# Kernel tuning notes

Hardware: AMD Instinct MI355X
Metric: run time of the kernel (lower is better)

## Reference

```python
import math
import jax, jax.numpy as jnp
from jax import lax


D_MODEL = 1024
BATCH = 8
SEQ = 2048
DEPTH = 1
DEC_BATCH = 128
DEC_SEQ = 4
PAST_LEN = 16384

D_SSM = D_MODEL
SSM_HEAD_DIM = 64
SSM_HEADS = D_SSM // SSM_HEAD_DIM
SSM_GROUPS = 2
SSM_STATE = 128
SSM_CONV = 4
SSM_CHUNK = 128
D_XBC = D_SSM + 2 * SSM_GROUPS * SSM_STATE
D_POOL = D_MODEL
POOL_WINDOWS = (2, 4, 8, 16)
POOL_GROUPS = len(POOL_WINDOWS)
POOL_GROUP_DIM = D_POOL // POOL_GROUPS
POOL_HIST = max(POOL_WINDOWS) - 1
D_MIX = D_SSM + D_POOL
D_IN_PROJ = D_SSM + D_XBC + SSM_HEADS + D_POOL
N_MEM = 256
MEM_HEADS = 4
MEM_HEAD_DIM = D_MODEL // MEM_HEADS
D_FF = 2816
FFN_CONV = 3
EPS = 1e-6


def rmsnorm(x, g):
    xf = x.astype(jnp.float32)
    y = xf * lax.rsqrt(jnp.mean(xf * xf, axis=-1, keepdims=True) + EPS)
    return (y * g.astype(jnp.float32)).astype(x.dtype)


def gated_group_rmsnorm(y, z, g):
    shp = y.shape
    t = (y * jax.nn.silu(z)).astype(jnp.float32).reshape(shp[:-1] + (SSM_GROUPS, shp[-1] // SSM_GROUPS))
    t = t * lax.rsqrt(jnp.mean(t * t, axis=-1, keepdims=True) + EPS)
    return (t.reshape(shp) * g.astype(jnp.float32)).astype(y.dtype)


def causal_dwconv(prev, x, w, b):
    width = w.shape[0]
    seqlen = x.shape[1]
    ext = jnp.concatenate([prev, x], axis=1)
    y = b + sum(ext[:, k:k + seqlen] * w[k] for k in range(width))
    return y, ext[:, ext.shape[1] - (width - 1):]


def ssd_chunked(x, dt, a, b_in, c_in, h0):
    bsz, seqlen, n_heads, hd = x.shape
    n_groups, n_state = b_in.shape[2], b_in.shape[3]
    rep = n_heads // n_groups
    q = min(SSM_CHUNK, seqlen)
    nc = -(-seqlen // q)
    pad = nc * q - seqlen
    f32 = jnp.float32

    def chunked(t):
        t = jnp.pad(t.astype(f32), [(0, 0), (0, pad)] + [(0, 0)] * (t.ndim - 2))
        return t.reshape((bsz, nc, q) + t.shape[2:])

    xdt = chunked(x * dt[..., None]).reshape(bsz, nc, q, n_groups, rep, hd)
    da = chunked(dt * a).reshape(bsz, nc, q, n_groups, rep)
    bc = chunked(b_in)
    cc = chunked(c_in)
    acs = jnp.cumsum(da, axis=2)
    seg = acs[:, :, :, None] - acs[:, :, None, :]
    causal = jnp.tril(jnp.ones((q, q), dtype=bool))[None, None, :, :, None, None]
    decay = jnp.where(causal, jnp.exp(jnp.where(causal, seg, 0.0)), 0.0)
    cb = jnp.einsum('bclgn,bcsgn->bclsg', cc, bc)
    y_diag = jnp.einsum('bclsg,bclsgr,bcsgrp->bclgrp', cb, decay, xdt)
    decay_end = jnp.exp(acs[:, :, -1:] - acs)
    chunk_states = jnp.einsum('bcsgn,bcsgr,bcsgrp->bcgrpn', bc, decay_end, xdt)
    chunk_decay = jnp.exp(acs[:, :, -1])

    def step(h, inp):
        s, dcy = inp
        return h * dcy[..., None, None] + s, h

    h_init = h0.astype(f32).reshape(bsz, n_groups, rep, hd, n_state)
    h_final, h_prev = lax.scan(step, h_init, (jnp.moveaxis(chunk_states, 1, 0), jnp.moveaxis(chunk_decay, 1, 0)))
    h_prev = jnp.moveaxis(h_prev, 0, 1)
    y_off = jnp.einsum('bclgn,bcgrpn,bclgr->bclgrp', cc, h_prev, jnp.exp(acs))
    y = (y_diag + y_off).reshape(bsz, nc * q, n_heads, hd)[:, :seqlen]
    return y.astype(x.dtype), h_final.reshape(bsz, n_heads, hd, n_state).astype(h0.dtype)


def multiscale_pool(prev, v, start):
    seqlen = v.shape[1]
    ext = jnp.concatenate([prev, v], axis=1)
    cs = jnp.pad(jnp.cumsum(ext.astype(jnp.float32), axis=1), [(0, 0), (1, 0), (0, 0)])
    pos = start + jnp.arange(seqlen)
    e = POOL_HIST + 1
    outs = []
    for gi, w in enumerate(POOL_WINDOWS):
        lo, hi = gi * POOL_GROUP_DIM, (gi + 1) * POOL_GROUP_DIM
        win = cs[:, e:e + seqlen, lo:hi] - cs[:, e - w:e - w + seqlen, lo:hi]
        cnt = jnp.minimum(pos + 1, w).astype(jnp.float32)[None, :, None]
        outs.append(win / cnt)
    pooled = jnp.concatenate(outs, axis=-1) - v.astype(jnp.float32)
    return pooled.astype(v.dtype), ext[:, ext.shape[1] - POOL_HIST:]


def memory_kv(mem, norm_memkv, w_mk, w_mv):
    bsz = mem.shape[0]
    hm = rmsnorm(mem, norm_memkv)
    k = (hm @ w_mk).reshape(bsz, N_MEM, MEM_HEADS, MEM_HEAD_DIM)
    v = (hm @ w_mv).reshape(bsz, N_MEM, MEM_HEADS, MEM_HEAD_DIM)
    return k, v


def hybrid_layer(x, mem_k, mem_v, ssm_h, conv_buf, pool_buf, ffn_buf, start,
                 norm_mix, w_in, ssm_conv_w, ssm_conv_b, ssm_dt_bias, ssm_a_log, ssm_d, ssm_norm,
                 w_pool, pool_scale, w_out, norm_mem, w_mq, w_mo,
                 norm_ffn, w_up, ffn_conv_w, ffn_conv_b, w_down):
    bsz, seqlen, _ = x.shape
    f32 = jnp.float32
    h = rmsnorm(x, norm_mix)
    proj = h @ w_in
    z, xbc, dt_raw, v_pool = jnp.split(proj, [D_SSM, D_SSM + D_XBC, D_SSM + D_XBC + SSM_HEADS], axis=-1)
    xbc, conv_new = causal_dwconv(conv_buf, xbc, ssm_conv_w, ssm_conv_b)
    xbc = jax.nn.silu(xbc)
    xs, b_ssm, c_ssm = jnp.split(xbc, [D_SSM, D_SSM + SSM_GROUPS * SSM_STATE], axis=-1)
    xs = xs.reshape(bsz, seqlen, SSM_HEADS, SSM_HEAD_DIM)
    dt = jax.nn.softplus((dt_raw + ssm_dt_bias).astype(f32))
    a = -jnp.exp(ssm_a_log.astype(f32))
    y, ssm_new = ssd_chunked(xs, dt, a,
                             b_ssm.reshape(bsz, seqlen, SSM_GROUPS, SSM_STATE),
                             c_ssm.reshape(bsz, seqlen, SSM_GROUPS, SSM_STATE), ssm_h)
    y = y + xs * ssm_d[:, None]
    y = gated_group_rmsnorm(y.reshape(bsz, seqlen, D_SSM), z, ssm_norm)
    pooled, pool_new = multiscale_pool(pool_buf, v_pool, start)
    pooled = jnp.einsum('blgc,gcd->blgd', pooled.reshape(bsz, seqlen, POOL_GROUPS, POOL_GROUP_DIM), w_pool)
    pooled = pooled.reshape(bsz, seqlen, D_POOL) * pool_scale
    x = x + jnp.concatenate([y, pooled], axis=-1) @ w_out
    h = rmsnorm(x, norm_mem)
    qm = (h @ w_mq).reshape(bsz, seqlen, MEM_HEADS, MEM_HEAD_DIM)
    s = jnp.einsum('blhd,bmhd->bhlm', qm, mem_k).astype(f32) * (MEM_HEAD_DIM ** -0.5)
    pr = jax.nn.softmax(s, axis=-1).astype(x.dtype)
    o = jnp.einsum('bhlm,bmhd->blhd', pr, mem_v).reshape(bsz, seqlen, D_MODEL)
    x = x + o @ w_mo
    h = rmsnorm(x, norm_ffn)
    u = h @ w_up
    u, ffn_new = causal_dwconv(ffn_buf, u, ffn_conv_w, ffn_conv_b)
    g, val = jnp.split(u, [D_FF], axis=-1)
    x = x + (jax.nn.silu(g) * val) @ w_down
    return x, ssm_new, conv_new, pool_new, ffn_new


def setup_inputs(seed: int = 0) -> dict:
    key = jax.random.key(seed)
    ks = iter(jax.random.split(key, 48))
    f32 = jnp.float32

    def nrm(shape, scale):
        return jax.random.normal(next(ks), shape, f32) * scale

    def gain(shape):
        return 1.0 + nrm(shape, 0.02)

    dt0 = jnp.exp(jax.random.uniform(next(ks), (DEPTH, SSM_HEADS), f32)
                  * (math.log(0.1) - math.log(0.001)) + math.log(0.001))
    dt_bias = dt0 + jnp.log(-jnp.expm1(-dt0))
    a_log = jnp.log(jax.random.uniform(next(ks), (DEPTH, SSM_HEADS), f32, 1.0, 16.0))
    return {
        'x_prompt': nrm((BATCH, SEQ, D_MODEL), 1.0),
        'x_sample': nrm((DEC_BATCH, DEC_SEQ, D_MODEL), 1.0),
        'mem_prompt': nrm((BATCH, N_MEM, D_MODEL), 1.0),
        'state_ssm': nrm((DEPTH, DEC_BATCH, SSM_HEADS, SSM_HEAD_DIM, SSM_STATE), 0.1),
        'state_ssm_conv': nrm((DEPTH, DEC_BATCH, SSM_CONV - 1, D_XBC), 1.0),
        'state_pool': nrm((DEPTH, DEC_BATCH, POOL_HIST, D_POOL), 1.0),
        'state_ffn_conv': nrm((DEPTH, DEC_BATCH, FFN_CONV - 1, 2 * D_FF), 1.0),
        'cache_mem_k': nrm((DEPTH, DEC_BATCH, N_MEM, MEM_HEADS, MEM_HEAD_DIM), 1.0),
        'cache_mem_v': nrm((DEPTH, DEC_BATCH, N_MEM, MEM_HEADS, MEM_HEAD_DIM), 1.0),
        'norm_mix': gain((DEPTH, D_MODEL)),
        'w_in': nrm((DEPTH, D_MODEL, D_IN_PROJ), D_MODEL ** -0.5),
        'ssm_conv_w': nrm((DEPTH, SSM_CONV, D_XBC), 0.5),
        'ssm_conv_b': nrm((DEPTH, D_XBC), 0.02),
        'ssm_dt_bias': dt_bias,
        'ssm_a_log': a_log,
        'ssm_d': 1.0 + nrm((DEPTH, SSM_HEADS), 0.1),
        'ssm_norm': gain((DEPTH, D_SSM)),
        'w_pool': nrm((DEPTH, POOL_GROUPS, POOL_GROUP_DIM, POOL_GROUP_DIM), POOL_GROUP_DIM ** -0.5),
        'pool_scale': 1.0 + nrm((DEPTH, D_POOL), 0.1),
        'w_out': nrm((DEPTH, D_MIX, D_MODEL), D_MIX ** -0.5),
        'norm_mem': gain((DEPTH, D_MODEL)),
        'norm_memkv': gain((DEPTH, D_MODEL)),
        'w_mq': nrm((DEPTH, D_MODEL, D_MODEL), D_MODEL ** -0.5),
        'w_mk': nrm((DEPTH, D_MODEL, D_MODEL), D_MODEL ** -0.5),
        'w_mv': nrm((DEPTH, D_MODEL, D_MODEL), D_MODEL ** -0.5),
        'w_mo': nrm((DEPTH, D_MODEL, D_MODEL), D_MODEL ** -0.5),
        'norm_ffn': gain((DEPTH, D_MODEL)),
        'w_up': nrm((DEPTH, D_MODEL, 2 * D_FF), D_MODEL ** -0.5),
        'ffn_conv_w': nrm((DEPTH, FFN_CONV, 2 * D_FF), 0.5),
        'ffn_conv_b': nrm((DEPTH, 2 * D_FF), 0.02),
        'w_down': nrm((DEPTH, D_FF, D_MODEL), D_FF ** -0.5),
        'final_norm': gain((D_MODEL,)),
    }


def reference(x_prompt, x_sample, mem_prompt, state_ssm, state_ssm_conv, state_pool, state_ffn_conv,
              cache_mem_k, cache_mem_v,
              norm_mix, w_in, ssm_conv_w, ssm_conv_b, ssm_dt_bias, ssm_a_log, ssm_d, ssm_norm,
              w_pool, pool_scale, w_out, norm_mem, norm_memkv, w_mq, w_mk, w_mv, w_mo,
              norm_ffn, w_up, ffn_conv_w, ffn_conv_b, w_down, final_norm):
    layer_params = [norm_mix, w_in, ssm_conv_w, ssm_conv_b, ssm_dt_bias, ssm_a_log, ssm_d, ssm_norm,
                    w_pool, pool_scale, w_out, norm_mem, w_mq, w_mo,
# ... rest of the reference not shown
```

## Files before the change

kernel.hip:

```cpp
#include <hip/hip_runtime.h>
#include <hip/hip_cooperative_groups.h>
#include <cstdio>
namespace cg = cooperative_groups;

typedef unsigned short bf16_t;
typedef short bf16x8 __attribute__((ext_vector_type(8)));
typedef short s16x4 __attribute__((ext_vector_type(4)));
typedef float f32x4 __attribute__((ext_vector_type(4)));
typedef unsigned u32x4 __attribute__((ext_vector_type(4)));
typedef unsigned u32x2 __attribute__((ext_vector_type(2)));
#define LDSB __attribute__((address_space(3)))

constexpr int TP = 16384, TS = 512, TT = TP + TS;
constexpr int NTHR = 512;
constexpr int LDS_BYTES = 139264 + 256;
constexpr float EPS = 1e-6f;
#ifndef PHASE_MASK
#define PHASE_MASK 0xFFFF
#endif
#ifndef REPEAT_MASK
#define REPEAT_MASK 0
#endif
#ifndef PROBE3
#define PROBE3 0
// ... 9 lines not shown
constexpr size_t O_CONVP = O_SSMS + (size_t)128 * 16 * 64 * 128;
constexpr size_t O_CONVS = O_CONVP + (size_t)8 * 3 * 1536;
constexpr size_t O_POOLP = O_CONVS + (size_t)128 * 3 * 1536;
constexpr size_t O_POOLS = O_POOLP + (size_t)8 * 15 * 1024;
constexpr size_t O_FFNP = O_POOLS + (size_t)128 * 15 * 1024;
constexpr size_t O_FFNS = O_FFNP + (size_t)8 * 2 * 5632;
constexpr size_t O_MK = O_FFNS + (size_t)128 * 2 * 5632;
constexpr size_t O_MV = O_MK + (size_t)8 * 256 * 1024;

constexpr size_t W_WIN = 0;
constexpr size_t W_WPOOL = W_WIN + (size_t)3584 * 1024 * 2;
constexpr size_t W_WOUT = W_WPOOL + (size_t)4 * 256 * 256 * 2;
constexpr size_t W_WMQ = W_WOUT + (size_t)1024 * 2048 * 2;
constexpr size_t W_WMK = W_WMQ + (size_t)1024 * 1024 * 2;
constexpr size_t W_WMV = W_WMK + (size_t)1024 * 1024 * 2;
constexpr size_t W_WMO = W_WMV + (size_t)1024 * 1024 * 2;
constexpr size_t W_WUP = W_WMO + (size_t)1024 * 1024 * 2;
constexpr size_t W_WDOWN = W_WUP + (size_t)5632 * 1024 * 2;
constexpr size_t W_H = W_WDOWN + (size_t)1024 * 2816 * 2;
constexpr size_t W_HM = W_H + (size_t)TT * 1024 * 2;
constexpr size_t W_KB = W_HM + (size_t)2048 * 1024 * 2;
constexpr size_t W_VT = W_KB + (size_t)2048 * 1024 * 2;
constexpr size_t W_DT = W_VT + (size_t)2048 * 1024 * 2;
constexpr size_t W_XRES = W_DT + (size_t)TT * 16 * 4;
constexpr size_t W_ARENA = W_XRES + (size_t)TT * 1024 * 4;
constexpr size_t W_Z = W_ARENA;
constexpr size_t W_PROJ2 = W_Z + (size_t)TT * 1024 * 2;
constexpr size_t W_XACT = W_PROJ2 + (size_t)TT * 2560 * 2;
constexpr size_t W_POOLED = W_XACT + (size_t)TT * 1536 * 2;
constexpr size_t W_Y = W_POOLED + (size_t)TT * 1024 * 2;
constexpr size_t W_MIX = W_Y + (size_t)TT * 1024 * 2;
constexpr size_t W_END_A = W_MIX + (size_t)TT * 2048 * 2;
constexpr size_t W_Q = W_PROJ2;
constexpr size_t W_P = W_Q + (size_t)TT * 1024 * 2;
constexpr size_t W_O = W_P + (size_t)TP * 1024 * 2;
constexpr size_t W_U = W_ARENA;
constexpr size_t W_ACT = W_U + (size_t)TT * 5632 * 2;
constexpr size_t W_END_C = W_ACT + (size_t)TT * 2816 * 2;
constexpr size_t W_BAR = W_END_A;
constexpr size_t W_SS1 = W_BAR + 16384;
constexpr size_t W_SS2 = W_SS1 + (size_t)TT * 4;
constexpr size_t W_SS3 = W_SS2 + (size_t)TT * 4;
constexpr size_t W_WLO = W_SS3 + (size_t)TT * 4;
constexpr size_t W_TOTAL = W_WLO + (size_t)1024 * 1024 * 2;
static_assert(W_O + (size_t)TT * 1024 * 2 <= W_POOLED, "era B overflow");
static_assert(W_END_C <= W_END_A, "era C overflow");

struct Params {
    const float *x_prompt, *x_sample, *mem_prompt, *state_ssm, *state_conv, *state_pool, *state_ffn, *cache_k, *cache_v;
    const float *norm_mix, *w_in, *conv_w, *conv_b, *dt_bias, *a_log, *ssm_d, *ssm_norm, *w_pool, *pool_scale, *w_out;
    const float *norm_mem, *norm_memkv, *w_mq, *w_mk, *w_mv, *w_mo, *norm_ffn, *w_up, *ffn_w, *ffn_b, *w_down, *final_norm;
    float* out;
    char* ws;
    int ph_lo, ph_hi;
};

typedef const __attribute__((address_space(4))) Params* PP;

__device__ __forceinline__ unsigned pk2(float lo, float hi) { unsigned r; asm("v_cvt_pk_bf16_f32 %0, %1, %2" : "=v"(r) : "v"(lo), "v"(hi)); return r; }
__device__ __forceinline__ bf16_t f2bf(float f) { return (bf16_t)(pk2(f, 0.f) & 0xffffu); }
__device__ __forceinline__ float bf2f(bf16_t b) { return __uint_as_float(((unsigned)b) << 16); }
__device__ __forceinline__ float bflo(unsigned u) { return __uint_as_float(u << 16); }
__device__ __forceinline__ float bfhi(unsigned u) { return __uint_as_float(u & 0xffff0000u); }
__device__ __forceinline__ void unpack8(u32x4 v, float (&f)[8]) {
    f[0] = bflo(v.x); f[1] = bfhi(v.x); f[2] = bflo(v.y); f[3] = bfhi(v.y); f[4] = bflo(v.z); f[5] = bfhi(v.z); f[6] = bflo(v.w); f[7] = bfhi(v.w);
}
__device__ __forceinline__ u32x4 pack8(const float (&f)[8]) { u32x4 r; r.x = pk2(f[0], f[1]); r.y = pk2(f[2], f[3]); r.z = pk2(f[4], f[5]); r.w = pk2(f[6], f[7]); return r; }
__device__ __forceinline__ float wave_sum(float v) {
#pragma unroll
    for (int o = 1; o < 64; o <<= 1) v += __shfl_xor(v, o);
    return v;
}
__device__ __forceinline__ float wave_max(float v) {
#pragma unroll
    for (int o = 1; o < 64; o <<= 1) v = fmaxf(v, __shfl_xor(v, o));
    return v;
}
__device__ __forceinline__ float silu_f(float x) { return x / (1.0f + __expf(-x)); }

constexpr int HTB = 128 * 64 * 2;
__device__ __forceinline__ int lds_byte(int r, int c) { const int st = (r >> 4) * 2 + (c >> 5), rr = r & 15, cc = c & 31, ob = rr * 64 + cc * 2; return st * 1024 + (ob ^ (((ob >> 9) & 1) << 5)); }
__device__ __forceinline__ void stage_rc(int b, int& R, int& C) { const int st = b / 1024, sb = b % 1024, swz = sb ^ (((sb >> 9) & 1) << 5); R = (st >> 1) * 16 + swz / 64; C = (st & 1) * 32 + (swz % 64) / 2; }

enum { E_PROJ = 0, E_MEMKV, E_POOL, E_OUT, E_Q, E_QK, E_PV, E_MO, E_UP, E_DOWN, E_FOLD };

template <int EK>
__device__ __forceinline__ float epi_apply(PP P, int row, int col, f32x4 v) {
    char* ws = P->ws;
    if constexpr (EK == E_PROJ) {
        u32x2 o; o.x = pk2(v[0], v[1]); o.y = pk2(v[2], v[3]);
        if (col < 1024) *(u32x2*)((bf16_t*)(ws + W_Z) + (size_t)row * 1024 + col) = o;
        else *(u32x2*)((bf16_t*)(ws + W_PROJ2) + (size_t)row * 2560 + (col - 1024)) = o;
    } else if constexpr (EK == E_MEMKV) {
        if (col < 1024) {
            *(f32x4*)(P->out + O_MK + (size_t)row * 1024 + col) = v;
            u32x2 o; o.x = pk2(v[0], v[1]); o.y = pk2(v[2], v[3]);
            *(u32x2*)((bf16_t*)(ws + W_KB) + (size_t)row * 1024 + col) = o;
        } else {
            const int c = col - 1024;
            *(f32x4*)(P->out + O_MV + (size_t)row * 1024 + c) = v;
            const int b = row >> 8, m = row & 255, hh = c >> 8, d = c & 255;
            bf16_t* vt = (bf16_t*)(ws + W_VT) + ((size_t)(b * 4 + hh) * 256 + d) * 256 + m;
#pragma unroll
            for (int j = 0; j < 4; ++j) vt[j * 256] = f2bf(v[j]);
        }
    } else if constexpr (EK == E_POOL) {
        const f32x4 sc = *(const f32x4*)(P->pool_scale + col);
        u32x2 o; o.x = pk2(v[0] * sc[0], v[1] * sc[1]); o.y = pk2(v[2] * sc[2], v[3] * sc[3]);
        *(u32x2*)((bf16_t*)(ws + W_MIX) + (size_t)row * 2048 + 1024 + col) = o;
    } else if constexpr (EK == E_OUT) {
        const float* xin = row < TP ? P->x_prompt + (size_t)row * 1024 : P->x_sample + (size_t)(row - TP) * 1024;
        const f32x4 x = *(const f32x4*)(xin + col) + v;
        u32x2 o; o.x = pk2(x[0], x[1]); o.y = pk2(x[2], x[3]);
        *(u32x2*)((bf16_t*)(ws + W_H) + (size_t)row * 1024 + col) = o;
        return (x[0] * x[0] + x[1] * x[1]) + (x[2] * x[2] + x[3] * x[3]);
    } else if constexpr (EK == E_Q) {
        u32x2 o; o.x = pk2(v[0], v[1]); o.y = pk2(v[2], v[3]);
        *(u32x2*)((bf16_t*)(ws + W_Q) + (size_t)row * 1024 + col) = o;
    } else if constexpr (EK == E_PV) {
        u32x2 o; o.x = pk2(v[0], v[1]); o.y = pk2(v[2], v[3]);
        *(u32x2*)((bf16_t*)(ws + W_O) + (size_t)row * 1024 + col) = o;
    } else if constexpr (EK == E_MO || EK == E_DOWN) {
        u32x2* hp = (u32x2*)((bf16_t*)(ws + W_H) + (size_t)row * 1024 + col);
        const u32x2 hv = *hp;
        const f32x4 x = (f32x4){bflo(hv.x), bfhi(hv.x), bflo(hv.y), bfhi(hv.y)} + v;
        u32x2 o; o.x = pk2(x[0], x[1]); o.y = pk2(x[2], x[3]);
        *hp = o;
        return (x[0] * x[0] + x[1] * x[1]) + (x[2] * x[2] + x[3] * x[3]);
    } else if constexpr (EK == E_UP) {
        u32x2 o; o.x = pk2(v[0], v[1]); o.y = pk2(v[2], v[3]);
        *(u32x2*)((bf16_t*)(ws + W_U) + (size_t)row * 5632 + col) = o;
    }
    return 0.f;
}
template <int EK>
__device__ __forceinline__ float epi_rowscale(PP P, int row) {
    if constexpr (EK == E_Q) return rsqrtf(((const float*)(P->ws + W_SS1))[row] * (1.0f / 1024.0f) + EPS) * 0.0625f;
    else if constexpr (EK == E_UP) return rsqrtf(((const float*)(P->ws + W_SS2))[row] * (1.0f / 1024.0f) + EPS);
    else return 1.0f;
}
__device__ __forceinline__ float epi_apply_rt(PP P, int ekind, int row, int col, f32x4 v) {
    switch (ekind) {
    case E_FOLD: { u32x2 o; o.x = pk2(v[0], v[1]); o.y = pk2(v[2], v[3]); *(u32x2*)((bf16_t*)(P->ws + W_WOUT) + (size_t)row * 2048 + 1024 + col) = o; return 0.f; }
    case E_OUT: return epi_apply<E_OUT>(P, row, col, v);
    case E_Q: return epi_apply<E_Q>(P, row, col, v * epi_rowscale<E_Q>(P, row));
    case E_MO: return epi_apply<E_MO>(P, row, col, v);
    default: return epi_apply<E_DOWN>(P, row, col, v);
    }
}
template <int EK>
__device__ __forceinline__ void epi_loop(PP P, const f32x4 (&acc)[2][2][4][2], int rbase, int cbase, int fq) {
    if constexpr (EK == E_PROJ || EK == E_UP) {
        const int cb8 = cbase + 4 * fq;
#pragma unroll
        for (int ai = 0; ai < 2; ++ai)
#pragma unroll
            for (int m = 0; m < 4; ++m) {
                const int row = rbase + ai * 128 + m * 16;
                const float rs = epi_rowscale<EK>(P, row);
#pragma unroll
                for (int bj = 0; bj < 2; ++bj) {
                    const f32x4 v0 = acc[ai][bj][m][0] * rs, v1 = acc[ai][bj][m][1] * rs;
                    u32x4 o; o.x = pk2(v0[0], v0[1]); o.y = pk2(v0[2], v0[3]); o.z = pk2(v1[0], v1[1]); o.w = pk2(v1[2], v1[3]);
                    const int col = cb8 + bj * 128;
                    if constexpr (EK == E_UP) *(u32x4*)((bf16_t*)(P->ws + W_U) + (size_t)row * 5632 + col) = o;
                    else { if (col < 1024) *(u32x4*)((bf16_t*)(P->ws + W_Z) + (size_t)row * 1024 + col) = o;
                           else *(u32x4*)((bf16_t*)(P->ws + W_PROJ2) + (size_t)row * 2560 + (col - 1024)) = o; }
                }
            }
        return;
    }
#pragma unroll
    for (int ai = 0; ai < 2; ++ai)
#pragma unroll
        for (int m = 0; m < 4; ++m) {
            const int row = rbase + ai * 128 + m * 16;
            const float rs = epi_rowscale<EK>(P, row);
            float ss = 0.f;
#pragma unroll
            for (int bj = 0; bj < 2; ++bj)
#pragma unroll
                for (int n = 0; n < 2; ++n) {
                    if constexpr (EK == E_Q || EK == E_UP) ss += epi_apply<EK>(P, row, cbase + bj * 128 + n * 16, acc[ai][bj][m][n] * rs);
                    else ss += epi_apply<EK>(P, row, cbase + bj * 128 + n * 16, acc[ai][bj][m][n]);
                }
            if constexpr (EK == E_OUT || EK == E_MO || EK == E_DOWN) {
                ss += __shfl_xor(ss, 16); ss += __shfl_xor(ss, 32);
                if (fq == 0) unsafeAtomicAdd((float*)(P->ws + (EK == E_OUT ? W_SS1 : EK == E_MO ? W_SS2 : W_SS3)) + row, ss);
            }
        }
}

struct PhaseCfg { const char* A; const char* B; int lda, ldb, K, nbig, nsmall, ncol64, ekind; };
__device__ __forceinline__ PhaseCfg phase_cfg(PP P, int gp) {
    const char* ws = P->ws; PhaseCfg c;
    switch (gp) {
    case 1:  c.A = ws + W_H;      c.B = ws + W_WIN;   c.lda = 1024; c.ldb = 1024; c.K = 1024; c.nbig = 66 * 14 + 64; c.nsmall = 512; c.ncol64 = 16; c.ekind = E_PROJ; break;
    case 3:  c.A = ws + W_POOLED; c.B = ws + W_WPOOL; c.lda = 1024; c.ldb = 256;  c.K = 256;  c.nbig = 256; c.nsmall = 256; c.ncol64 = 16; c.ekind = E_POOL; break;
    case 5:  c.A = ws + W_MIX;    c.B = ws + W_WOUT;  c.lda = 2048; c.ldb = 2048; c.K = 2048; c.nbig = 256; c.nsmall = 256; c.ncol64 = 16; c.ekind = E_OUT; break;
    case 7:  c.A = ws + W_H;      c.B = ws + W_WMQ;   c.lda = 1024; c.ldb = 1024; c.K = 1024; c.nbig = 256; c.nsmall = 256; c.ncol64 = 16; c.ekind = E_Q; break;
    case 8:  c.A = ws + W_Q;      c.B = ws + W_KB;    c.lda = 1024; c.ldb = 1024; c.K = 256;  c.nbig = 256; c.nsmall = 0;   c.ncol64 = 16; c.ekind = E_QK; break;
    case 9:  c.A = ws + W_P;      c.B = ws + W_VT;    c.lda = 1024; c.ldb = 256;  c.K = 256;  c.nbig = 256; c.nsmall = 0;   c.ncol64 = 16; c.ekind = E_PV; break;
    case 10: c.A = ws + W_O;      c.B = ws + W_WMO;   c.lda = 1024; c.ldb = 1024; c.K = 1024; c.nbig = 256; c.nsmall = 256; c.ncol64 = 16; c.ekind = E_MO; break;
    case 12: c.A = ws + W_H;      c.B = ws + W_WUP;   c.lda = 1024; c.ldb = 1024; c.K = 1024; c.nbig = 66 * 22; c.nsmall = 0; c.ncol64 = 88; c.ekind = E_UP; break;
    default: c.A = ws + W_ACT;    c.B = ws + W_WDOWN; c.lda = 2816; c.ldb = 2816; c.K = 2816; c.nbig = 256; c.nsmall = 256; c.ncol64 = 16; c.ekind = E_DOWN; break;
    }
    return c;
}
struct UnitD { const char* A; const char* B; int row0, col0, ekind; };
__device__ __forceinline__ void map_unit(int L, int nM, int nN, int& pm, int& pn) {
    const int nwg = nM * nN, q = nwg >> 3, r = nwg & 7, xcd = L & 7, off = L >> 3;
    const int wgid = (xcd < r ? xcd * (q + 1) : r * (q + 1) + (xcd - r) * q) + off;
    const int nig = 8 * nN, gid = wgid / nig, fm = gid * 8, gsz = (nM - fm) < 8 ? (nM - fm) : 8;
    const int w = wgid - gid * nig;
    pm = fm + w % gsz; pn = w / gsz;
}
__device__ __forceinline__ UnitD unit_decode(PP P, const PhaseCfg& c, int gp, int L) {
    UnitD d; d.ekind = c.ekind;
    int pm, pn;
    switch (gp) {
    case 1:
        if (L < 924) { map_unit(L, 66, 14, pm, pn); d.A = c.A + (size_t)pm * 256 * 2048; d.B = c.B + (size_t)pn * 256 * 2048; }
        else { map_unit(L - 924, 8, 8, pm, pn); d.A = P->ws + W_HM + (size_t)pm * 256 * 2048; d.B = P->ws + W_WMK + (size_t)pn * 256 * 2048; d.ekind = E_MEMKV; }
        break;
    case 3: map_unit(L, 64, 4, pm, pn); d.A = c.A + (size_t)pm * 256 * 2048 + pn * 512; d.B = c.B + (size_t)pn * 131072; break;
    case 8: map_unit(L, 64, 4, pm, pn); d.A = c.A + (size_t)pm * 256 * 2048 + pn * 512; d.B = c.B + (size_t)(pm >> 3) * 256 * 2048 + pn * 512; break;
    case 9: map_unit(L, 64, 4, pm, pn); d.A = c.A + (size_t)pm * 256 * 2048 + pn * 512; d.B = c.B + (size_t)((pm >> 3) * 4 + pn) * 131072; break;
    case 12: map_unit(L, 66, 22, pm, pn); d.A = c.A + (size_t)pm * 256 * 2048; d.B = c.B + (size_t)pn * 256 * 2048; break;
    default: map_unit(L, 64, 4, pm, pn); d.A = c.A + (size_t)pm * 256 * c.lda * 2; d.B = c.B + (size_t)pn * 256 * c.ldb * 2; break;
    }
    d.row0 = pm * 256; d.col0 = pn * 256;
    return d;
}

__device__ __forceinline__ void gemm_phase(PP P, int gp, char* shm_g, int lb, int blk, int nblk, const int tid) {
    LDSB unsigned char* lds = (LDSB unsigned char*)shm_g;
    const int wid = __builtin_amdgcn_readfirstlane(tid >> 6), lane = tid & 63, wr = wid >> 2, wc = wid & 3, fr = lane & 15, fq = lane >> 4;
    const PhaseCfg cfg = phase_cfg(P, gp);
    const int K = cfg.K, nt = K / 64;
    unsigned voffA, voffB;
    { int R, C; stage_rc(tid * 16, R, C); voffA = (unsigned)(R * cfg.lda + C) * 2u; voffB = (unsigned)(R * cfg.ldb + C) * 2u; }
    const size_t qstepvoffA = (size_t)64 * cfg.lda * 2, qstepvoffB = (size_t)64 * cfg.ldb * 2;
    const size_t kstep = 128;
    const size_t hstepA = (size_t)128 * cfg.lda * 2, hstepB = (size_t)128 * cfg.ldb * 2;
    const unsigned ldsw = (unsigned)wid * 1024u;
    const int aoff = lds_byte(wr * 64 + fr, fq * 8), boff = lds_byte(wc * 32 + fr, fq * 8);
    const bool chain = (cfg.ekind != E_QK);
#define G_SA(b, h) (((b) * 2 + (h)) * HTB)
#define G_SB(b, h) ((4 + (b) * 2 + (h)) * HTB)
#define G_STAGE(bufoff, gbase, voff) do { \
// ... 45 lines not shown
                G_STAGE(G_SB(0, 1), b2 + hstepB, voffB);
                G_WAIT_V(6); G_BAR; G_MMA(1, 1, At, B1); G_BAR;
                G_LDB(B0, 1, 0); G_SCHED; G_LDA(At, 1, 0); G_STAGE(G_SA(0, 1), a2 + hstepA, voffA);
                G_WAIT_L(8); G_BAR; G_WAIT_L(0); G_MMA(0, 0, At, B0); G_BAR; G_SCHED;
                G_LDB(B1, 1, 1); G_STAGE(G_SB(1, 0), b3, voffB);
                G_BAR; G_WAIT_L(0); G_MMA(0, 1, At, B1); G_BAR;
                G_LDA(At, 1, 1); G_STAGE(G_SA(1, 0), a3, voffA);
                G_BAR; G_WAIT_L(0); G_MMA(1, 0, At, B0); G_BAR; G_SCHED;
                G_STAGE(G_SB(1, 1), b3 + hstepB, voffB);
                G_WAIT_V(6); G_BAR; G_MMA(1, 1, At, B1); G_BAR;
            }
            if (chain) {
                const int rbase = cur.row0 + wr * 64 + fr, cbase = cur.col0 + wc * 32 + fq * 4;
                switch (cur.ekind) {
                case E_PROJ: epi_loop<E_PROJ>(P, acc, rbase, cbase, fq); break;
                case E_MEMKV: epi_loop<E_MEMKV>(P, acc, rbase, cbase, fq); break;
                case E_POOL: epi_loop<E_POOL>(P, acc, rbase, cbase, fq); break;
                case E_OUT: epi_loop<E_OUT>(P, acc, rbase, cbase, fq); break;
                case E_Q: epi_loop<E_Q>(P, acc, rbase, cbase, fq); break;
                case E_PV: epi_loop<E_PV>(P, acc, rbase, cbase, fq); break;
                case E_MO: epi_loop<E_MO>(P, acc, rbase, cbase, fq); break;
                case E_UP: epi_loop<E_UP>(P, acc, rbase, cbase, fq); break;
                default: epi_loop<E_DOWN>(P, acc, rbase, cbase, fq); break;
                }
            }
            if (!has_next) break;
#pragma unroll
            for (int a = 0; a < 2; ++a)
#pragma unroll
                for (int b = 0; b < 2; ++b)
#pragma unroll
                    for (int m = 0; m < 4; ++m)
#pragma unroll
                        for (int n = 0; n < 2; ++n) acc[a][b][m][n] = (f32x4){0.f, 0.f, 0.f, 0.f};
            cur = nxt; cA = nA; cB = nB; u += nblk;
        }
        G_WAIT_V(0);
        if (wr == 0) G_BAR;
        G_BAR;
        if (!chain) {
            float* redm = (float*)(shm_g + 131072);
            float* reds = (float*)(shm_g + 135168);
#pragma unroll
            for (int ai = 0; ai < 2; ++ai)
#pragma unroll
                for (int m = 0; m < 4; ++m) {
                    float t = -3.0e38f;
#pragma unroll
                    for (int bj = 0; bj < 2; ++bj)
#pragma unroll
                        for (int n = 0; n < 2; ++n)
#pragma unroll
                            for (int j = 0; j < 4; ++j) t = fmaxf(t, acc[ai][bj][m][n][j]);
                    t = fmaxf(t, __shfl_xor(t, 16)); t = fmaxf(t, __shfl_xor(t, 32));
                    if (fq == 0) redm[(ai * 128 + wr * 64 + m * 16 + fr) * 4 + wc] = t;
                }
            __syncthreads();
#pragma unroll
            for (int ai = 0; ai < 2; ++ai)
#pragma unroll
                for (int m = 0; m < 4; ++m) {
                    const f32x4 r = *(const f32x4*)(redm + (ai * 128 + wr * 64 + m * 16 + fr) * 4);
                    const float M = fmaxf(fmaxf(r[0], r[1]), fmaxf(r[2], r[3]));
                    float s = 0.f;
#pragma unroll
                    for (int bj = 0; bj < 2; ++bj)
#pragma unroll
                        for (int n = 0; n < 2; ++n)
#pragma unroll
                            for (int j = 0; j < 4; ++j) { const float e = __expf(acc[ai][bj][m][n][j] - M); acc[ai][bj][m][n][j] = e; s += e; }
                    s += __shfl_xor(s, 16); s += __shfl_xor(s, 32);
                    if (fq == 0) reds[(ai * 128 + wr * 64 + m * 16 + fr) * 4 + wc] = s;
                }
            __syncthreads();
#pragma unroll
            for (int ai = 0; ai < 2; ++ai)
#pragma unroll
                for (int m = 0; m < 4; ++m) {
                    const int rl = ai * 128 + wr * 64 + m * 16 + fr;
                    const f32x4 r = *(const f32x4*)(reds + rl * 4);
                    const float inv = 1.0f / ((r[0] + r[1]) + (r[2] + r[3]));
                    bf16_t* prow = (bf16_t*)(P->ws + W_P) + (size_t)(cur.row0 + rl) * 1024 + cur.col0;
#pragma unroll
                    for (int bj = 0; bj < 2; ++bj)
#pragma unroll
                        for (int n = 0; n < 2; ++n) {
                            const f32x4 v = acc[ai][bj][m][n];
                            u32x2 o; o.x = pk2(v[0] * inv, v[1] * inv); o.y = pk2(v[2] * inv, v[3] * inv);
                            *(u32x2*)(prow + bj * 128 + wc * 32 + n * 16 + fq * 4) = o;
                        }
                }
            __syncthreads();
        }
        u += nblk;
    }
#undef G_SA
#undef G_SB
#undef G_STAGE
#undef G_LDA
#undef G_LDB
#undef G_MMA
    const int rot = cfg.nbig % nblk;
    for (int s0 = (lb - rot + nblk) % nblk; s0 < cfg.nsmall; s0 += nblk) {
        const int pr = s0 / cfg.ncol64, pc = s0 % cfg.ncol64;
        const int row0 = (gp == 1 ? 0 : TP) + pr * 32, col0 = pc * 64;
        int lda_s = cfg.lda, ldb_s = cfg.ldb, K_s = K, ek_s = cfg.ekind;
        const bf16_t* Ab; const bf16_t* Bb;
        if (gp == 1) {
            const int g = pc >> 2; lda_s = 1024; ldb_s = 256; K_s = 256; ek_s = E_FOLD;
            Ab = (const bf16_t*)(P->ws + W_WLO) + (size_t)row0 * 1024 + g * 256; Bb = (const bf16_t*)(P->ws + W_WPOOL) + (size_t)g * 65536 + (size_t)(col0 - g * 256) * 256;
        } else { Ab = (const bf16_t*)cfg.A + (size_t)row0 * cfg.lda; Bb = (const bf16_t*)cfg.B + (size_t)col0 * cfg.ldb; }
        const int kw = K_s >> 3, nks = kw >> 5;
        f32x4 acc[2][4];
#pragma unroll
        for (int mi = 0; mi < 2; ++mi)
#pragma unroll
            for (int ni = 0; ni < 4; ++ni) acc[mi][ni] = (f32x4){0.f, 0.f, 0.f, 0.f};
        const bf16_t* ap = Ab + (size_t)fr * lda_s + wid * kw + fq * 8;
        const bf16_t* bp = Bb + (size_t)fr * ldb_s + wid * kw + fq * 8;
        for (int ks0 = 0; ks0 < nks; ks0 += 4) {
            bf16x8 a[4][2], b[4][4];
#pragma unroll
            for (int q = 0; q < 4; ++q) {
                const bool ok = ks0 + q < nks;
#pragma unroll
                for (int mi = 0; mi < 2; ++mi) { bf16x8 z = {0, 0, 0, 0, 0, 0, 0, 0}; if (ok) z = *(const bf16x8*)(ap + (size_t)mi * 16 * lda_s + (ks0 + q) * 32); a[q][mi] = z; }
#pragma unroll
                for (int ni = 0; ni < 4; ++ni) { bf16x8 z = {0, 0, 0, 0, 0, 0, 0, 0}; if (ok) z = *(const bf16x8*)(bp + (size_t)ni * 16 * ldb_s + (ks0 + q) * 32); b[q][ni] = z; }
            }
#pragma unroll
            for (int q = 0; q < 4; ++q)
#pragma unroll
                for (int mi = 0; mi < 2; ++mi)
#pragma unroll
                    for (int ni = 0; ni < 4; ++ni) acc[mi][ni] = __builtin_amdgcn_mfma_f32_16x16x32_bf16(b[q][ni], a[q][mi], acc[mi][ni], 0, 0, 0);
        }
        float* red = (float*)shm_g;
#pragma unroll
        for (int mi = 0; mi < 2; ++mi)
#pragma unroll
            for (int ni = 0; ni < 4; ++ni) *(f32x4*)(red + wid * 2048 + (mi * 16 + fr) * 64 + ni * 16 + fq * 4) = acc[mi][ni];
        __syncthreads();
        {
            const int r = tid >> 4, c = (tid & 15) * 4;
            f32x4 v = *(const f32x4*)(red + r * 64 + c);
#pragma unroll
            for (int w = 1; w < 8; ++w) v += *(const f32x4*)(red + w * 2048 + r * 64 + c);
            float ss = epi_apply_rt(P, ek_s, row0 + r, col0 + c, v);
            if (cfg.ekind == E_OUT || cfg.ekind == E_MO || cfg.ekind == E_DOWN) {
                ss += __shfl_xor(ss, 1); ss += __shfl_xor(ss, 2); ss += __shfl_xor(ss, 4); ss += __shfl_xor(ss, 8);
                if ((tid & 15) == 0) unsafeAtomicAdd((float*)(P->ws + (cfg.ekind == E_OUT ? W_SS1 : cfg.ekind == E_MO ? W_SS2 : W_SS3)) + row0 + r, ss);
            }
        }
        __syncthreads();
    }
}

__device__ __forceinline__ int perm32(int rho) { const int n = rho >> 4, i = rho & 15; return 8 * (i >> 2) + 4 * n + (i & 3); }
struct TrDesc { const float* src; bf16_t* dst; const float* gain; int ld_src, ld_dst, k0, n0s, n0d, perm; };
__device__ __forceinline__ TrDesc tr_decode(PP P, int i) {
    char* ws = P->ws; TrDesc d; d.gain = nullptr; d.perm = 0;
    if (i < 896) { const int kt = i / 56, ntl = i % 56; d.n0d = ntl * 64; d.n0s = d.n0d < 2560 ? d.n0d : d.n0d + 16; d.src = P->w_in; d.ld_src = 3600; d.dst = (bf16_t*)(ws + W_WIN); d.ld_dst = 1024; d.k0 = kt * 64; d.perm = 1; return d; }
    i -= 896;
    if (i < 512) { const int kt = i >> 4, ntl = i & 15; d.ld_src = 1024; d.n0s = d.n0d = ntl * 64;
        if (kt < 16) { d.src = P->w_out; d.dst = (bf16_t*)(ws + W_WOUT); d.ld_dst = 2048; d.k0 = kt * 64; }
        else { d.src = P->w_out + (size_t)1024 * 1024; d.dst = (bf16_t*)(ws + W_WLO); d.ld_dst = 1024; d.k0 = (kt - 16) * 64; }
        return d; }
    i -= 512;
    if (i < 1024) { const int wsel = i >> 8, r = i & 255, kt = r >> 4, ntl = r & 15;
        d.src = wsel == 0 ? P->w_mq : wsel == 1 ? P->w_mk : wsel == 2 ? P->w_mv : P->w_mo;
        d.dst = (bf16_t*)(ws + (wsel == 0 ? W_WMQ : wsel == 1 ? W_WMK : wsel == 2 ? W_WMV : W_WMO));
        d.gain = wsel == 0 ? P->norm_mem : nullptr; d.ld_src = 1024; d.ld_dst = 1024; d.k0 = kt * 64; d.n0s = d.n0d = ntl * 64; return d; }
    i -= 1024;
    if (i < 1408) { const int kt = i / 88, ntl = i % 88; d.src = P->w_up; d.ld_src = 5632; d.dst = (bf16_t*)(ws + W_WUP); d.ld_dst = 1024; d.gain = P->norm_ffn; d.k0 = kt * 64; d.n0s = d.n0d = ntl * 64; d.perm = 1; return d; }
    i -= 1408;
    { const int kt = i >> 4, ntl = i & 15; d.src = P->w_down; d.ld_src = 1024; d.dst = (bf16_t*)(ws + W_WDOWN); d.ld_dst = 2816; d.k0 = kt * 64; d.n0s = d.n0d = ntl * 64; return d; }
}

__device__ __forceinline__ void phase_prep(PP P, char* shm, int blk, int nblk, const int tid) {
    const int wid = tid >> 6, lane = tid & 63;
    float* tiles = (float*)shm;
    float* wdt = (float*)(shm + 69632);
    for (int i = blk * NTHR + tid; i < 3 * TT; i += nblk * NTHR) ((float*)(P->ws + W_SS1))[i] = 0.f;
    for (int i = (blk * NTHR + tid) * 4; i < 4 * 65536; i += nblk * NTHR * 4) {
        const f32x4 wv = *(const f32x4*)(P->w_pool + i), sv = *(const f32x4*)(P->pool_scale + (i >> 16) * 256 + (i & 255));
        u32x2 o; o.x = pk2(wv[0] * sv[0], wv[1] * sv[1]); o.y = pk2(wv[2] * sv[2], wv[3] * sv[3]);
        *(u32x2*)((bf16_t*)(P->ws + W_WPOOL) + i) = o;
    }
    for (int i = tid; i < 1024 * 16; i += NTHR) { const int k = i >> 4, hd = i & 15; wdt[hd * 1024 + k] = P->w_in[(size_t)k * 3600 + 2560 + hd]; }
    __syncthreads();
    char* ws = P->ws;
    constexpr int NGRP = (TT + 2048) / 32;
    for (int it = blk; it < NGRP; it += nblk) {
        const int rbase = it * 32 + wid * 4;
        const bool ismem = rbase >= TT;
        f32x4 xv[4][4];
#pragma unroll
        for (int r = 0; r < 4; ++r) {
            const int row = (ismem ? rbase - TT : rbase) + r;
            const float* xr = ismem ? P->mem_prompt + (size_t)row * 1024 : (row < TP ? P->x_prompt + (size_t)row * 1024 : P->x_sample + (size_t)(row - TP) * 1024);
#pragma unroll
            for (int j = 0; j < 4; ++j) xv[r][j] = __builtin_nontemporal_load((const f32x4*)(xr + j * 256 + lane * 4));
        }
        const float* gg = ismem ? P->norm_memkv : P->norm_mix;
#pragma unroll
        for (int r = 0; r < 4; ++r) {
            const int row = (ismem ? rbase - TT : rbase) + r;
            bf16_t* orow = (bf16_t*)(ws + (ismem ? W_HM : W_H)) + (size_t)row * 1024;
            float ss = 0.f;
#pragma unroll
            for (int j = 0; j < 4; ++j) ss += xv[r][j][0] * xv[r][j][0] + xv[r][j][1] * xv[r][j][1] + xv[r][j][2] * xv[r][j][2] + xv[r][j][3] * xv[r][j][3];
            ss = wave_sum(ss);
            const float rstd = rsqrtf(ss * (1.0f / 1024.0f) + EPS);
#pragma unroll
            for (int j = 0; j < 4; ++j) { const f32x4 g4 = *(const f32x4*)(gg + j * 256 + lane * 4); xv[r][j] = xv[r][j] * rstd * g4;
                u32x2 o; o.x = pk2(xv[r][j][0], xv[r][j][1]); o.y = pk2(xv[r][j][2], xv[r][j][3]); *(u32x2*)(orow + j * 256 + lane * 4) = o; }
            if (!ismem) {
                float mine = 0.f;
#pragma unroll
                for (int hd = 0; hd < 16; ++hd) {
                    float acc = 0.f;
#pragma unroll
                    for (int j = 0; j < 4; ++j) { const f32x4 w4 = *(const f32x4*)(wdt + hd * 1024 + j * 256 + lane * 4); acc += xv[r][j][0] * w4[0] + xv[r][j][1] * w4[1] + xv[r][j][2] * w4[2] + xv[r][j][3] * w4[3]; }
                    acc = wave_sum(acc);
                    if (lane == hd) mine = acc;
                }
                if (lane < 16) { const float x = mine + P->dt_bias[lane]; const float ey = __expf(-fabsf(x)); const float l1p = ey < 0.03f ? ey * (1.0f - ey * (0.5f - ey * (0.33333333f - 0.25f * ey))) : __logf(1.0f + ey); const float sp = fmaxf(x, 0.f) + l1p; ((float*)(ws + W_DT))[(size_t)row * 16 + lane] = sp; }
            }
        }
    }
    __syncthreads();
    const int kr = tid >> 4, nc = (tid & 15) * 4, tn = tid >> 3, tk8 = (tid & 7) * 8;
    for (int it = blk; it < 4544; it += 4 * nblk) {
        f32x4 v[4][2];
#pragma unroll
        for (int q = 0; q < 4; ++q) {
            const int i = it + q * nblk;
            if (i < 4544) { const TrDesc d = tr_decode(P, i);
#pragma unroll
                for (int h = 0; h < 2; ++h) { const int k = kr + h * 32; f32x4 t = __builtin_nontemporal_load((const f32x4*)(d.src + (size_t)(d.k0 + k) * d.ld_src + d.n0s + nc)); if (d.gain) t *= d.gain[d.k0 + k]; v[q][h] = t; } }
        }
#pragma unroll
        for (int q = 0; q < 4; ++q) {
            if (it + q * nblk < 4544) { float* tile = tiles + q * (64 * 65);
#pragma unroll
                for (int h = 0; h < 2; ++h) { const int k = kr + h * 32; tile[k * 65 + nc + 0] = v[q][h][0]; tile[k * 65 + nc + 1] = v[q][h][1]; tile[k * 65 + nc + 2] = v[q][h][2]; tile[k * 65 + nc + 3] = v[q][h][3]; } }
        }
        __syncthreads();
#pragma unroll
        for (int q = 0; q < 4; ++q) {
            const int i = it + q * nblk;
            if (i < 4544) { const TrDesc d = tr_decode(P, i); const float* tile = tiles + q * (64 * 65); float f[8];
                const int sc = d.perm ? (tn & 32) + perm32(tn & 31) : tn;
#pragma unroll
                for (int e2 = 0; e2 < 8; ++e2) f[e2] = tile[(tk8 + e2) * 65 + sc];
                *(u32x4*)(d.dst + (size_t)(d.n0d + tn) * d.ld_dst + d.k0 + tk8) = pack8(f); }
        }
        __syncthreads();
    }
// ... 648 lines not shown
```

Before: 1.205 ms.

## Permute weight columns so all GEMM epilogues write 16-byte contiguous stores

```diff
diff --git a/kernel.hip b/kernel.hip
--- a/kernel.hip
+++ b/kernel.hip
@@ -115,6 +115,8 @@
 __device__ __forceinline__ int lds_byte(int r, int c) { const int st = (r >> 4) * 2 + (c >> 5), rr = r & 15, cc = c & 31, ob = rr * 64 + cc * 2; return st * 1024 + (ob ^ (((ob >> 9) & 1) << 5)); }
 __device__ __forceinline__ void stage_rc(int b, int& R, int& C) { const int st = b / 1024, sb = b % 1024, swz = sb ^ (((sb >> 9) & 1) << 5); R = (st >> 1) * 16 + swz / 64; C = (st & 1) * 32 + (swz % 64) / 2; }
 
+__device__ __forceinline__ int perm32(int rho) { const int n = rho >> 4, i = rho & 15; return 8 * (i >> 2) + 4 * n + (i & 3); }
+__device__ __forceinline__ int invperm32(int c) { return 16 * ((c >> 2) & 1) + 4 * (c >> 3) + (c & 3); }
 enum { E_PROJ = 0, E_MEMKV, E_POOL, E_OUT, E_Q, E_QK, E_PV, E_MO, E_UP, E_DOWN, E_FOLD };
 
 template <int EK>
@@ -128,12 +130,12 @@
         if (col < 1024) {
             *(f32x4*)(P->out + O_MK + (size_t)row * 1024 + col) = v;
             u32x2 o; o.x = pk2(v[0], v[1]); o.y = pk2(v[2], v[3]);
-            *(u32x2*)((bf16_t*)(ws + W_KB) + (size_t)row * 1024 + col) = o;
+            *(u32x2*)((bf16_t*)(ws + W_KB) + (size_t)((row & ~31) + invperm32(row & 31)) * 1024 + col) = o;
         } else {
             const int c = col - 1024;
             *(f32x4*)(P->out + O_MV + (size_t)row * 1024 + c) = v;
             const int b = row >> 8, m = row & 255, hh = c >> 8, d = c & 255;
-            bf16_t* vt = (bf16_t*)(ws + W_VT) + ((size_t)(b * 4 + hh) * 256 + d) * 256 + m;
+            bf16_t* vt = (bf16_t*)(ws + W_VT) + ((size_t)(b * 4 + hh) * 256 + (d & ~31) + invperm32(d & 31)) * 256 + m;
 #pragma unroll
             for (int j = 0; j < 4; ++j) vt[j * 256] = f2bf(v[j]);
         }
@@ -174,7 +176,7 @@
 }
 __device__ __forceinline__ float epi_apply_rt(PP P, int ekind, int row, int col, f32x4 v) {
     switch (ekind) {
-    case E_FOLD: { u32x2 o; o.x = pk2(v[0], v[1]); o.y = pk2(v[2], v[3]); *(u32x2*)((bf16_t*)(P->ws + W_WOUT) + (size_t)row * 2048 + 1024 + col) = o; return 0.f; }
+    case E_FOLD: { u32x2 o; o.x = pk2(v[0], v[1]); o.y = pk2(v[2], v[3]); const int prow = (row & ~31) + invperm32(row & 31); *(u32x2*)((bf16_t*)(P->ws + W_WOUT) + (size_t)prow * 2048 + 1024 + col) = o; return 0.f; }
     case E_OUT: return epi_apply<E_OUT>(P, row, col, v);
     case E_Q: return epi_apply<E_Q>(P, row, col, v * epi_rowscale<E_Q>(P, row));
     case E_MO: return epi_apply<E_MO>(P, row, col, v);
@@ -183,7 +185,7 @@
 }
 template <int EK>
 __device__ __forceinline__ void epi_loop(PP P, const f32x4 (&acc)[2][2][4][2], int rbase, int cbase, int fq) {
-    if constexpr (EK == E_PROJ || EK == E_UP) {
+    if constexpr (EK == E_PROJ || EK == E_UP || EK == E_Q || EK == E_PV || EK == E_OUT || EK == E_MO || EK == E_DOWN) {
         const int cb8 = cbase + 4 * fq;
 #pragma unroll
         for (int ai = 0; ai < 2; ++ai)
@@ -191,14 +193,32 @@
             for (int m = 0; m < 4; ++m) {
                 const int row = rbase + ai * 128 + m * 16;
                 const float rs = epi_rowscale<EK>(P, row);
+                float ss = 0.f;
 #pragma unroll
                 for (int bj = 0; bj < 2; ++bj) {
-                    const f32x4 v0 = acc[ai][bj][m][0] * rs, v1 = acc[ai][bj][m][1] * rs;
+                    f32x4 v0 = acc[ai][bj][m][0], v1 = acc[ai][bj][m][1];
+                    const int col = cb8 + bj * 128;
+                    if constexpr (EK == E_PROJ || EK == E_UP || EK == E_Q) { v0 *= rs; v1 *= rs; }
+                    if constexpr (EK == E_OUT) {
+                        const float* xin = (row < TP ? P->x_prompt + (size_t)row * 1024 : P->x_sample + (size_t)(row - TP) * 1024) + col;
+                        v0 += *(const f32x4*)xin; v1 += *(const f32x4*)(xin + 4);
+                    }
+                    if constexpr (EK == E_MO || EK == E_DOWN) {
+                        const u32x4 hv = *(const u32x4*)((const bf16_t*)(P->ws + W_H) + (size_t)row * 1024 + col);
+                        v0 += (f32x4){bflo(hv.x), bfhi(hv.x), bflo(hv.y), bfhi(hv.y)}; v1 += (f32x4){bflo(hv.z), bfhi(hv.z), bflo(hv.w), bfhi(hv.w)};
+                    }
+                    if constexpr (EK == E_OUT || EK == E_MO || EK == E_DOWN) ss += ((v0[0] * v0[0] + v0[1] * v0[1]) + (v0[2] * v0[2] + v0[3] * v0[3])) + ((v1[0] * v1[0] + v1[1] * v1[1]) + (v1[2] * v1[2] + v1[3] * v1[3]));
                     u32x4 o; o.x = pk2(v0[0], v0[1]); o.y = pk2(v0[2], v0[3]); o.z = pk2(v1[0], v1[1]); o.w = pk2(v1[2], v1[3]);
-                    const int col = cb8 + bj * 128;
                     if constexpr (EK == E_UP) *(u32x4*)((bf16_t*)(P->ws + W_U) + (size_t)row * 5632 + col) = o;
-                    else { if (col < 1024) *(u32x4*)((bf16_t*)(P->ws + W_Z) + (size_t)row * 1024 + col) = o;
+                    else if constexpr (EK == E_Q) *(u32x4*)((bf16_t*)(P->ws + W_Q) + (size_t)row * 1024 + col) = o;
+                    else if constexpr (EK == E_PV) *(u32x4*)((bf16_t*)(P->ws + W_O) + (size_t)row * 1024 + col) = o;
+                    else if constexpr (EK == E_PROJ) { if (col < 1024) *(u32x4*)((bf16_t*)(P->ws + W_Z) + (size_t)row * 1024 + col) = o;
                            else *(u32x4*)((bf16_t*)(P->ws + W_PROJ2) + (size_t)row * 2560 + (col - 1024)) = o; }
+                    else *(u32x4*)((bf16_t*)(P->ws + W_H) + (size_t)row * 1024 + col) = o;
+                }
+                if constexpr (EK == E_OUT || EK == E_MO || EK == E_DOWN) {
+                    ss += __shfl_xor(ss, 16); ss += __shfl_xor(ss, 32);
+                    if (fq == 0) unsafeAtomicAdd((float*)(P->ws + (EK == E_OUT ? W_SS1 : EK == E_MO ? W_SS2 : W_SS3)) + row, ss);
                 }
             }
         return;
@@ -410,13 +430,11 @@
                     const float inv = 1.0f / ((r[0] + r[1]) + (r[2] + r[3]));
                     bf16_t* prow = (bf16_t*)(P->ws + W_P) + (size_t)(cur.row0 + rl) * 1024 + cur.col0;
 #pragma unroll
-                    for (int bj = 0; bj < 2; ++bj)
-#pragma unroll
-                        for (int n = 0; n < 2; ++n) {
-                            const f32x4 v = acc[ai][bj][m][n];
-                            u32x2 o; o.x = pk2(v[0] * inv, v[1] * inv); o.y = pk2(v[2] * inv, v[3] * inv);
-                            *(u32x2*)(prow + bj * 128 + wc * 32 + n * 16 + fq * 4) = o;
-                        }
+                    for (int bj = 0; bj < 2; ++bj) {
+                        const f32x4 v0 = acc[ai][bj][m][0], v1 = acc[ai][bj][m][1];
+                        u32x4 o; o.x = pk2(v0[0] * inv, v0[1] * inv); o.y = pk2(v0[2] * inv, v0[3] * inv); o.z = pk2(v1[0] * inv, v1[1] * inv); o.w = pk2(v1[2] * inv, v1[3] * inv);
+                        *(u32x4*)(prow + bj * 128 + wc * 32 + fq * 8) = o;
+                    }
                 }
             __syncthreads();
         }
@@ -474,7 +492,8 @@
             f32x4 v = *(const f32x4*)(red + r * 64 + c);
 #pragma unroll
             for (int w = 1; w < 8; ++w) v += *(const f32x4*)(red + w * 2048 + r * 64 + c);
-            float ss = epi_apply_rt(P, ek_s, row0 + r, col0 + c, v);
+            const int cl = (gp == 1) ? c : (c & 32) + perm32(c & 31);
+            float ss = epi_apply_rt(P, ek_s, row0 + r, col0 + cl, v);
             if (cfg.ekind == E_OUT || cfg.ekind == E_MO || cfg.ekind == E_DOWN) {
                 ss += __shfl_xor(ss, 1); ss += __shfl_xor(ss, 2); ss += __shfl_xor(ss, 4); ss += __shfl_xor(ss, 8);
                 if ((tid & 15) == 0) unsafeAtomicAdd((float*)(P->ws + (cfg.ekind == E_OUT ? W_SS1 : cfg.ekind == E_MO ? W_SS2 : W_SS3)) + row0 + r, ss);
@@ -484,13 +503,13 @@
     }
 }
 
-__device__ __forceinline__ int perm32(int rho) { const int n = rho >> 4, i = rho & 15; return 8 * (i >> 2) + 4 * n + (i & 3); }
 struct TrDesc { const float* src; bf16_t* dst; const float* gain; int ld_src, ld_dst, k0, n0s, n0d, perm; };
 __device__ __forceinline__ TrDesc tr_decode(PP P, int i) {
     char* ws = P->ws; TrDesc d; d.gain = nullptr; d.perm = 0;
     if (i < 896) { const int kt = i / 56, ntl = i % 56; d.n0d = ntl * 64; d.n0s = d.n0d < 2560 ? d.n0d : d.n0d + 16; d.src = P->w_in; d.ld_src = 3600; d.dst = (bf16_t*)(ws + W_WIN); d.ld_dst = 1024; d.k0 = kt * 64; d.perm = 1; return d; }
     i -= 896;
     if (i < 512) { const int kt = i >> 4, ntl = i & 15; d.ld_src = 1024; d.n0s = d.n0d = ntl * 64;
+        d.perm = kt < 16 ? 1 : 0;
         if (kt < 16) { d.src = P->w_out; d.dst = (bf16_t*)(ws + W_WOUT); d.ld_dst = 2048; d.k0 = kt * 64; }
         else { d.src = P->w_out + (size_t)1024 * 1024; d.dst = (bf16_t*)(ws + W_WLO); d.ld_dst = 1024; d.k0 = (kt - 16) * 64; }
         return d; }
@@ -498,11 +517,11 @@
     if (i < 1024) { const int wsel = i >> 8, r = i & 255, kt = r >> 4, ntl = r & 15;
         d.src = wsel == 0 ? P->w_mq : wsel == 1 ? P->w_mk : wsel == 2 ? P->w_mv : P->w_mo;
         d.dst = (bf16_t*)(ws + (wsel == 0 ? W_WMQ : wsel == 1 ? W_WMK : wsel == 2 ? W_WMV : W_WMO));
-        d.gain = wsel == 0 ? P->norm_mem : nullptr; d.ld_src = 1024; d.ld_dst = 1024; d.k0 = kt * 64; d.n0s = d.n0d = ntl * 64; return d; }
+        d.gain = wsel == 0 ? P->norm_mem : nullptr; d.ld_src = 1024; d.ld_dst = 1024; d.k0 = kt * 64; d.n0s = d.n0d = ntl * 64; d.perm = (wsel == 0 || wsel == 3) ? 1 : 0; return d; }
     i -= 1024;
     if (i < 1408) { const int kt = i / 88, ntl = i % 88; d.src = P->w_up; d.ld_src = 5632; d.dst = (bf16_t*)(ws + W_WUP); d.ld_dst = 1024; d.gain = P->norm_ffn; d.k0 = kt * 64; d.n0s = d.n0d = ntl * 64; d.perm = 1; return d; }
     i -= 1408;
-    { const int kt = i >> 4, ntl = i & 15; d.src = P->w_down; d.ld_src = 1024; d.dst = (bf16_t*)(ws + W_WDOWN); d.ld_dst = 2816; d.k0 = kt * 64; d.n0s = d.n0d = ntl * 64; return d; }
+    { const int kt = i >> 4, ntl = i & 15; d.src = P->w_down; d.ld_src = 1024; d.dst = (bf16_t*)(ws + W_WDOWN); d.ld_dst = 2816; d.k0 = kt * 64; d.n0s = d.n0d = ntl * 64; d.perm = 1; return d; }
 }
 
 __device__ __forceinline__ void phase_prep(PP P, char* shm, int blk, int nblk, const int tid) {
```

After: 1.196 ms. About the same (-0.7%).
